# Optimization experiments

Hardware: AMD Instinct MI355X
Metric: run time of the kernel (lower is better)

The kernel has to match this reference:

```python
"""One hybrid streaming-encoder layer with parallel head groups (Hymba-style).

Inputs:  x (BATCH, SEQ, D_MODEL) float32 residual stream,
         c (BATCH, D_MODEL) float32 per-sequence conditioning vector,
         positions (BATCH, SEQ) int32 absolute stream positions (used by rotary),
         plus all learned parameters (stacked with a leading DEPTH axis).
Output:  (BATCH, SEQ, D_MODEL).

Per layer:
  adaLN(c) -> shift/scale/gate for the mixer and channel sub-layers
  mixer:   h = RMSNorm(x)*(1+scale)+shift; one combined input projection whose columns
           are split between (A) multi-head latent attention (low-rank q / kv latents,
           decoupled rotary key, QK-norm, chunk-causal dense attention) and (B) chunked
           attention over a 9-chunk key band with clipped relative-position bias and
           QK-norm; head-group outputs concatenated -> one output projection -> gated residual
  channel: h = RMSNorm(x)*(1+scale)+shift; gated MLP with causal depthwise conv (width 3)
           between up-projection and SiLU gate -> gated residual
"""
import jax, jax.numpy as jnp
from jax import lax

D_MODEL = 1024
BATCH = 16
SEQ = 2048
DEPTH = 1

CHUNK = 64
LEFT_CHUNKS = 8
BAND = (LEFT_CHUNKS + 1) * CHUNK
Q_BLOCK = 128
MLA_HEADS = 8
MLA_Q_RANK = 256
MLA_KV_RANK = 128
MLA_NOPE = 64
MLA_ROPE = 32
MLA_QK = MLA_NOPE + MLA_ROPE
MLA_V = 64
ROPE_THETA = 10000.0
CA_HEADS = 8
CA_HEAD_DIM = 64
REL_CLIP = 128
D_MIX = MLA_HEADS * MLA_V + CA_HEADS * CA_HEAD_DIM
D_IN = MLA_Q_RANK + MLA_KV_RANK + MLA_ROPE + 3 * CA_HEADS * CA_HEAD_DIM
D_FF = 2816
CONV_WIDTH = 3
N_MOD = 6
EPS = 1e-6
NEG_INF = -1e30


def rmsnorm(x, g):
    xf = x.astype(jnp.float32)
    y = xf * lax.rsqrt(jnp.mean(xf * xf, axis=-1, keepdims=True) + EPS)
    return (y * g.astype(jnp.float32)).astype(x.dtype)


def modulate(h, shift, scale):
    return h * (1 + scale[:, None, :]) + shift[:, None, :]


def rope(x, positions):
    half = x.shape[-1] // 2
    inv = jnp.power(ROPE_THETA, -jnp.arange(half, dtype=jnp.float32) / half)
    ang = positions.astype(jnp.float32)[..., None] * inv
    cos = jnp.cos(ang)[:, :, None, :]
    sin = jnp.sin(ang)[:, :, None, :]
    xf = x.astype(jnp.float32)
    x1, x2 = xf[..., :half], xf[..., half:]
    out = jnp.concatenate([x1 * cos - x2 * sin, x2 * cos + x1 * sin], axis=-1)
    return out.astype(x.dtype)


def mla_attention(q, k, v):
    B, S, H, Dq = q.shape
    nqb = S // Q_BLOCK
    scale = Dq ** -0.5
    key_chunk = jnp.arange(S) // CHUNK
    qb = q.reshape(B, nqb, Q_BLOCK, H, Dq).swapaxes(0, 1)

    def block(args):
        qi, i = args
        s = jnp.einsum('bqhd,bkhd->bhqk', qi, k,
                       preferred_element_type=jnp.float32) * scale
        q_chunk = (i * Q_BLOCK + jnp.arange(Q_BLOCK)) // CHUNK
        mask = key_chunk[None, :] <= q_chunk[:, None]
        s = jnp.where(mask[None, None], s, NEG_INF)
        p = jax.nn.softmax(s, axis=-1).astype(v.dtype)
        return jnp.einsum('bhqk,bkhd->bqhd', p, v)

    o = lax.map(block, (qb, jnp.arange(nqb)))
    return o.swapaxes(0, 1).reshape(B, S, H * v.shape[-1])


def chunk_attention(q, k, v, rel_bias):
    B, S, H, D = q.shape
    nc = S // CHUNK
    pad = LEFT_CHUNKS * CHUNK
    scale = D ** -0.5
    k_pad = jnp.pad(k, ((0, 0), (pad, 0), (0, 0), (0, 0)))
    v_pad = jnp.pad(v, ((0, 0), (pad, 0), (0, 0), (0, 0)))
    qi = jnp.arange(CHUNK)
    kj = jnp.arange(BAND)
    rel = (pad + qi[:, None]) - kj[None, :]
    bias = rel_bias[:, jnp.clip(rel, -REL_CLIP, REL_CLIP) + REL_CLIP].astype(jnp.float32)
    qc = q.reshape(B, nc, CHUNK, H, D).swapaxes(0, 1)

    def one_chunk(args):
        qch, ci = args
        kb = lax.dynamic_slice_in_dim(k_pad, ci * CHUNK, BAND, axis=1)
        vb = lax.dynamic_slice_in_dim(v_pad, ci * CHUNK, BAND, axis=1)
        s = jnp.einsum('bqhd,bkhd->bhqk', qch, kb,
                       preferred_element_type=jnp.float32) * scale + bias[None]
        valid = kj >= (LEFT_CHUNKS - ci) * CHUNK
        s = jnp.where(valid[None, None, None, :], s, NEG_INF)
        p = jax.nn.softmax(s, axis=-1).astype(vb.dtype)
        return jnp.einsum('bhqk,bkhd->bqhd', p, vb)

    o = lax.map(one_chunk, (qc, jnp.arange(nc)))
    return o.swapaxes(0, 1).reshape(B, S, H * D)


def causal_dwconv(u, w, b):
    S = u.shape[1]
    up = jnp.pad(u, ((0, 0), (CONV_WIDTH - 1, 0), (0, 0)))
    out = up[:, 0:S] * w[0]
    for j in range(1, CONV_WIDTH):
        out = out + up[:, j:j + S] * w[j]
    return out + b


def setup_inputs(seed: int = 0) -> dict:
    key = jax.random.key(seed)
    ks = jax.random.split(key, 24)
    f32 = jnp.float32

    def nrm(k, shape, fan_in):
        return jax.random.normal(k, shape, f32) * (fan_in ** -0.5)

    def gain(k, shape):
        return 1.0 + 0.05 * jax.random.normal(k, shape, f32)

    L = DEPTH
    x = jax.random.normal(ks[0], (BATCH, SEQ, D_MODEL), f32)
    c = jax.random.normal(ks[1], (BATCH, D_MODEL), f32)
    offsets = jax.random.randint(ks[2], (BATCH, 1), 0, 4096, dtype=jnp.int32)
    positions = (offsets + jnp.arange(SEQ, dtype=jnp.int32)[None, :]).astype(jnp.int32)
    return {
        "x": x,
        "c": c,
        "positions": positions,
        "w_ada": nrm(ks[3], (L, D_MODEL, N_MOD * D_MODEL), D_MODEL),
        "b_ada": 0.02 * jax.random.normal(ks[4], (L, N_MOD * D_MODEL), f32),
        "g_attn_norm": gain(ks[5], (L, D_MODEL)),
        "w_in": nrm(ks[6], (L, D_MODEL, D_IN), D_MODEL),
        "g_q_latent": gain(ks[7], (L, MLA_Q_RANK)),
        "g_kv_latent": gain(ks[8], (L, MLA_KV_RANK)),
        "w_q_up": nrm(ks[9], (L, MLA_Q_RANK, MLA_HEADS * MLA_QK), MLA_Q_RANK),
        "w_kv_up": nrm(ks[10], (L, MLA_KV_RANK, MLA_HEADS * (MLA_NOPE + MLA_V)), MLA_KV_RANK),
        "g_mla_q": gain(ks[11], (L, MLA_QK)),
        "g_mla_k": gain(ks[12], (L, MLA_QK)),
        "g_ca_q": gain(ks[13], (L, CA_HEAD_DIM)),
        "g_ca_k": gain(ks[14], (L, CA_HEAD_DIM)),
        "rel_bias": 0.5 * jax.random.normal(ks[15], (L, CA_HEADS, 2 * REL_CLIP + 1), f32),
        "w_out": nrm(ks[16], (L, D_MIX, D_MODEL), D_MIX),
        "g_mlp_norm": gain(ks[17], (L, D_MODEL)),
        "w_up": nrm(ks[18], (L, D_MODEL, 2 * D_FF), D_MODEL),
        "conv_w": nrm(ks[19], (L, CONV_WIDTH, 2 * D_FF), CONV_WIDTH),
        "conv_b": 0.02 * jax.random.normal(ks[20], (L, 2 * D_FF), f32),
        "w_down": nrm(ks[21], (L, D_FF, D_MODEL), D_FF),
    }


def reference(x, c, positions, w_ada, b_ada, g_attn_norm, w_in, g_q_latent, g_kv_latent,
              w_q_up, w_kv_up, g_mla_q, g_mla_k, g_ca_q, g_ca_k, rel_bias, w_out,
              g_mlp_norm, w_up, conv_w, conv_b, w_down):
    B, S, _ = x.shape
    split_pts = [MLA_Q_RANK, MLA_Q_RANK + MLA_KV_RANK, MLA_Q_RANK + MLA_KV_RANK + MLA_ROPE]
    for l in range(DEPTH):
        mod = jnp.dot(jax.nn.silu(c), w_ada[l]) + b_ada[l]
        sh_a, sc_a, g_a, sh_m, sc_m, g_m = jnp.split(mod, N_MOD, axis=-1)

        h = modulate(rmsnorm(x, g_attn_norm[l]), sh_a, sc_a)
        proj = jnp.dot(h, w_in[l])
        q_lat, kv_lat, k_rope, ca_qkv = jnp.split(proj, split_pts, axis=-1)

        q = jnp.dot(rmsnorm(q_lat, g_q_latent[l]), w_q_up[l]).reshape(B, S, MLA_HEADS, MLA_QK)
        kv = jnp.dot(rmsnorm(kv_lat, g_kv_latent[l]), w_kv_up[l]).reshape(B, S, MLA_HEADS, MLA_NOPE + MLA_V)
        k_nope, v = kv[..., :MLA_NOPE], kv[..., MLA_NOPE:]
        k = jnp.concatenate(
            [k_nope, jnp.broadcast_to(k_rope[:, :, None, :], (B, S, MLA_HEADS, MLA_ROPE))], axis=-1)
        q = rmsnorm(q, g_mla_q[l])
        k = rmsnorm(k, g_mla_k[l])
        q = jnp.concatenate([q[..., :MLA_NOPE], rope(q[..., MLA_NOPE:], positions)], axis=-1)
        k = jnp.concatenate([k[..., :MLA_NOPE], rope(k[..., MLA_NOPE:], positions)], axis=-1)
        o_mla = mla_attention(q, k, v)

        ca = ca_qkv.reshape(B, S, 3, CA_HEADS, CA_HEAD_DIM)
        cq = rmsnorm(ca[:, :, 0], g_ca_q[l])
        ck = rmsnorm(ca[:, :, 1], g_ca_k[l])
        cv = ca[:, :, 2]
        o_ca = chunk_attention(cq, ck, cv, rel_bias[l])

        mixed = jnp.dot(jnp.concatenate([o_mla, o_ca], axis=-1), w_out[l])
        x = x + g_a[:, None, :] * mixed

        h = modulate(rmsnorm(x, g_mlp_norm[l]), sh_m, sc_m)
        u = causal_dwconv(jnp.dot(h, w_up[l]), conv_w[l], conv_b[l])
        gate, val = jnp.split(u, 2, axis=-1)
        x = x + g_m[:, None, :] * jnp.dot(jax.nn.silu(gate) * val, w_down[l])
    return x
```

## Files before the change

### kernel.hip

```cpp
#include <hip/hip_runtime.h>
#include <cstdio>
#include <cstdint>

#define LAS __attribute__((address_space(3)))
#define GAS __attribute__((address_space(1)))
typedef unsigned short bf16_t;
typedef short bf16x8 __attribute__((ext_vector_type(8)));
typedef short s16x4 __attribute__((ext_vector_type(4)));
typedef float f32x2 __attribute__((ext_vector_type(2)));
typedef float f32x4 __attribute__((ext_vector_type(4)));
typedef float f32x16 __attribute__((ext_vector_type(16)));
typedef unsigned u32x2 __attribute__((ext_vector_type(2)));
typedef unsigned u32x4 __attribute__((ext_vector_type(4)));
typedef __bf16 bf16x2_t __attribute__((ext_vector_type(2)));

#ifndef MK_N_LAUNCHES
#define MK_N_LAUNCHES 1
#endif

constexpr int BATCH = 16, SEQ = 2048, DM = 1024, MTOK = BATCH * SEQ;
constexpr int NMOD = 6 * DM;
constexpr int DFF = 2816, DFF2 = 5632;
constexpr float EPS = 1e-6f;
constexpr float LOG2E = 1.4426950408889634f;
// ... 40 lines not shown
    const size_t hstep = (size_t)HALF * K * 2;
    const size_t tstep = 2 * hstep;
    const unsigned ldsw = (unsigned)wid * 1024u;
    const int aoff = lds_byte(wr * 64 + fr, fq * 8), boff = lds_byte(wc * 32 + fr, fq * 8);
#define PG8_SA(b, h) (((b) * 2 + (h)) * HTB)
#define PG8_SB(b, h) ((4 + (b) * 2 + (h)) * HTB)
#define PG8_STAGE(bufoff, gbase, voff) do { _Pragma("unroll") for (int _i = 0; _i < 2; ++_i) \
        __builtin_amdgcn_global_load_lds((const unsigned*)((const char*)(gbase) + (voff)[_i]), (LAS unsigned*)(lds + (bufoff) + ldsw + _i * 8192), 16, 0, 0); } while (0)
#define PG8_LDA(dst, b, h) do { _Pragma("unroll") for (int m = 0; m < 4; ++m) _Pragma("unroll") for (int k = 0; k < 2; ++k) dst[m][k] = *(const LAS bf16x8*)(lds + PG8_SA(b, h) + aoff + m * 2048 + k * 1024); } while (0)
#define PG8_LDB(dst, b, h) do { _Pragma("unroll") for (int n = 0; n < 2; ++n) _Pragma("unroll") for (int k = 0; k < 2; ++k) dst[n][k] = *(const LAS bf16x8*)(lds + PG8_SB(b, h) + boff + n * 2048 + k * 1024); } while (0)
#define PG8_MMA(ai, bj, At, Bt) do { __builtin_amdgcn_s_setprio(1); _Pragma("unroll") for (int m = 0; m < 4; ++m) _Pragma("unroll") for (int n = 0; n < 2; ++n) _Pragma("unroll") for (int k = 0; k < 2; ++k) \
        acc[ai][bj][m][n] = __builtin_amdgcn_mfma_f32_16x16x32_bf16(Bt[n][k], At[m][k], acc[ai][bj][m][n], 0, 0, 0); __builtin_amdgcn_s_setprio(0); } while (0)
#define PG8_WAIT_V(n) asm volatile("s_waitcnt vmcnt(" #n ")" ::: "memory")
#define PG8_WAIT_L(n) asm volatile("s_waitcnt lgkmcnt(" #n ")" ::: "memory")
#define PG8_BAR __builtin_amdgcn_s_barrier()
#define PG8_SCHED __builtin_amdgcn_sched_barrier(0)
    Unit cur, nxt; int ui = 0;
    if (!S.next(0, cur)) return;
    f32x4 acc[2][2][4][2];
#pragma unroll
    for (int a = 0; a < 2; ++a)
#pragma unroll
        for (int b = 0; b < 2; ++b)
#pragma unroll
            for (int m = 0; m < 4; ++m)
#pragma unroll
                for (int n = 0; n < 2; ++n) acc[a][b][m][n] = (f32x4){0.f, 0.f, 0.f, 0.f};
    bf16x8 At[4][2], B0[2][2], B1[2][2];
    const char* cA = (const char*)(cur.pn < g.nsplit ? g.A : g.A2) + (size_t)cur.pm * tstep; const char* cB = (const char*)g.Bt + (size_t)cur.pn * tstep;
    PG8_STAGE(PG8_SB(0, 0), cB, voffB); PG8_STAGE(PG8_SB(0, 1), cB + hstep, voffB); PG8_STAGE(PG8_SA(0, 0), cA, voffA); PG8_STAGE(PG8_SA(0, 1), cA + hstep, voffA);
    if (wr == 1) PG8_BAR;
    PG8_WAIT_V(2); PG8_BAR;
    PG8_STAGE(PG8_SB(1, 0), cB + kstep, voffB); PG8_STAGE(PG8_SA(1, 0), cA + kstep, voffA); PG8_STAGE(PG8_SB(1, 1), cB + hstep + kstep, voffB);
    PG8_WAIT_V(6); PG8_BAR;
    for (;;) {
        const bool has_next = S.next(ui + 1, nxt);
        const char* nA = has_next ? (const char*)(nxt.pn < g.nsplit ? g.A : g.A2) + (size_t)nxt.pm * tstep : cA; const char* nB = has_next ? (const char*)g.Bt + (size_t)nxt.pn * tstep : cB;
        for (int t = 0; t < nt; t += 2) {
            const bool last = (t == nt - 2);
            const char* a1 = cA + (size_t)(t + 1) * kstep;
            const char* a2 = last ? nA : cA + (size_t)(t + 2) * kstep; const char* b2 = last ? nB : cB + (size_t)(t + 2) * kstep;
            const char* a3 = a2 + kstep; const char* b3 = b2 + kstep;
            PG8_LDB(B0, 0, 0); PG8_LDB(B1, 0, 1); PG8_SCHED; PG8_LDA(At, 0, 0); PG8_STAGE(PG8_SA(1, 1), a1 + hstep, voffA);
            PG8_WAIT_V(8); PG8_WAIT_L(0); PG8_BAR; PG8_MMA(0, 0, At, B0); PG8_MMA(0, 1, At, B1); PG8_BAR; PG8_SCHED;
            PG8_LDA(At, 0, 1); PG8_STAGE(PG8_SB(0, 0), b2, voffB); PG8_STAGE(PG8_SB(0, 1), b2 + hstep, voffB); PG8_STAGE(PG8_SA(0, 0), a2, voffA);
            PG8_WAIT_V(8); PG8_WAIT_L(0); PG8_BAR; PG8_MMA(1, 0, At, B0); PG8_MMA(1, 1, At, B1); PG8_BAR; PG8_SCHED;
            PG8_LDB(B0, 1, 0); PG8_LDB(B1, 1, 1); PG8_SCHED; PG8_LDA(At, 1, 0); PG8_STAGE(PG8_SA(0, 1), a2 + hstep, voffA);
            PG8_WAIT_V(8); PG8_WAIT_L(0); PG8_BAR; PG8_MMA(0, 0, At, B0); PG8_MMA(0, 1, At, B1); PG8_BAR; PG8_SCHED;
            PG8_LDA(At, 1, 1); PG8_STAGE(PG8_SB(1, 0), b3, voffB); PG8_STAGE(PG8_SB(1, 1), b3 + hstep, voffB); PG8_STAGE(PG8_SA(1, 0), a3, voffA);
            PG8_WAIT_V(8); PG8_WAIT_L(0); PG8_BAR; PG8_MMA(1, 0, At, B0); PG8_MMA(1, 1, At, B1); PG8_BAR; PG8_SCHED;
        }
        if (wr == 0) PG8_BAR;
        E(acc, cur, wr, wc, fr, fq, xl);
        if (!has_next) break;
#pragma unroll
        for (int a = 0; a < 2; ++a)
#pragma unroll
            for (int b = 0; b < 2; ++b)
#pragma unroll
                for (int m = 0; m < 4; ++m)
#pragma unroll
                    for (int n = 0; n < 2; ++n) acc[a][b][m][n] = (f32x4){0.f, 0.f, 0.f, 0.f};
        cur = nxt; cA = nA; cB = nB; ++ui;
        if (wr == 1) PG8_BAR;
    }
    PG8_WAIT_V(0);
    PG8_BAR;
#undef PG8_SA
#undef PG8_SB
#undef PG8_STAGE
#undef PG8_LDA
#undef PG8_LDB
#undef PG8_MMA
#undef PG8_WAIT_V
#undef PG8_WAIT_L
#undef PG8_BAR
#undef PG8_SCHED
}
}
using pg8::Unit;

constexpr size_t MiB = 1u << 20;
constexpr size_t WS_CTL = 0, CTL_ZERO_BYTES = 64 * 1024;
constexpr size_t WS_MOD = 1 * MiB;
constexpr size_t WS_COS = 2 * MiB, WS_SIN = 4 * MiB;
constexpr size_t WS_KR = 6 * MiB;
constexpr size_t WS_SSR = 10 * MiB;
constexpr size_t WS_WIN = 11 * MiB;
constexpr size_t WS_WQUP = 15 * MiB;
constexpr size_t WS_WKVUP = WS_WQUP + 512 * 1024;
constexpr size_t WS_WOUT = 16 * MiB;
constexpr size_t WS_WUP = 18 * MiB;
constexpr size_t WS_WDOWN = 29 * MiB;
constexpr size_t WS_XN = 36 * MiB;
constexpr size_t WS_QLN = 100 * MiB, WS_KVLN = 116 * MiB;
constexpr size_t WS_CQ = 132 * MiB, WS_CK = 164 * MiB, WS_CV = 196 * MiB;
constexpr size_t WS_QM = 228 * MiB, WS_KM = 276 * MiB;
constexpr size_t WS_VM = 324 * MiB;
constexpr size_t WS_OM = WS_XN;
constexpr size_t WS_ACT = 100 * MiB;
constexpr size_t WS_X1 = 276 * MiB;
constexpr size_t WS_RAW4 = 404 * MiB;
constexpr size_t WS_END = 448 * MiB;
static_assert(WS_ACT + (size_t)MTOK * DFF * 2 <= WS_X1 && WS_X1 + (size_t)MTOK * DM * 4 <= WS_RAW4 && WS_RAW4 + (size_t)512 * 4 * DFF2 * 4 <= WS_END, "overlay map");
constexpr int CW_BAR = 1024;


struct EpiIn {
    static constexpr bool APERM = false;
    unsigned char* ws; const float *g_ql, *g_kvl, *g_caq, *g_cak;
    __device__ __forceinline__ void operator()(const f32x4 (&acc)[2][2][4][2], const Unit& u, int wr, int wc, int fr, int fq, LAS float* red) const {
        asm volatile("" : "+v"(fr), "+v"(fq), "+s"(wr), "+s"(wc));
        const int rl0 = wr * 64 + fr; const size_t row0 = (size_t)u.pm * 256 + rl0; const int pn = u.pn;
        bf16_t* const QLN = (bf16_t*)(ws + WS_QLN); bf16_t* const KVLN = (bf16_t*)(ws + WS_KVLN); bf16_t* const CQ = (bf16_t*)(ws + WS_CQ); bf16_t* const CK = (bf16_t*)(ws + WS_CK); bf16_t* const CV = (bf16_t*)(ws + WS_CV);
        float* const KR = (float*)(ws + WS_KR); float* const SSR = (float*)(ws + WS_SSR);
        if (pn >= 6) {
            bf16_t* base = CV + (pn - 6) * 256 + wc * 32 + 8 * fq;
#pragma unroll
            for (int ai = 0; ai < 2; ++ai)
#pragma unroll
                for (int m = 0; m < 4; ++m) { bf16_t* rp = base + (row0 + ai * 128 + m * 16) * 512;
#pragma unroll
                    for (int bj = 0; bj < 2; ++bj) *(u32x4*)(rp + bj * 128) = pack8(acc[ai][bj][m][0], acc[ai][bj][m][1]); }
        } else if (pn >= 2) {
            const bool isq = pn < 4; const int head = 4 * ((pn - 2) & 1) + wc; const float* g = isq ? g_caq : g_cak; const float sc = isq ? C2_CA : 1.0f;
            f32x4 gv[2][2];
#pragma unroll
            for (int bj = 0; bj < 2; ++bj)
#pragma unroll
                for (int n = 0; n < 2; ++n) gv[bj][n] = *(const f32x4*)(g + 32 * bj + 8 * fq + 4 * n) * sc;
            bf16_t* base = (isq ? CQ : CK) + head * 64 + 8 * fq;
#pragma unroll
            for (int ai = 0; ai < 2; ++ai)
#pragma unroll
                for (int m = 0; m < 4; ++m) {
                    float ss = (dot4(acc[ai][0][m][0]) + dot4(acc[ai][0][m][1])) + (dot4(acc[ai][1][m][0]) + dot4(acc[ai][1][m][1]));
                    ss += __shfl_xor(ss, 16); ss += __shfl_xor(ss, 32);
                    const float r = rsqrtf(ss * (1.0f / 64.0f) + EPS);
                    bf16_t* rp = base + (row0 + ai * 128 + m * 16) * 512;
#pragma unroll
                    for (int bj = 0; bj < 2; ++bj) *(u32x4*)(rp + bj * 32) = pack8(acc[ai][bj][m][0] * r * gv[bj][0], acc[ai][bj][m][1] * r * gv[bj][1]);
                }
        } else if (pn == 0) {
#pragma unroll
            for (int ai = 0; ai < 2; ++ai)
#pragma unroll
                for (int m = 0; m < 4; ++m) {
                    float ss = (dot4(acc[ai][0][m][0]) + dot4(acc[ai][0][m][1])) + (dot4(acc[ai][1][m][0]) + dot4(acc[ai][1][m][1]));
                    ss += __shfl_xor(ss, 16); ss += __shfl_xor(ss, 32);
                    if (fq == 0) red[(ai * 128 + m * 16 + rl0) * 8 + wc] = ss;
                }
            LDS_BARRIER();
            f32x4 gv[2][2];
#pragma unroll
            for (int bj = 0; bj < 2; ++bj)
#pragma unroll
                for (int n = 0; n < 2; ++n) gv[bj][n] = *(const f32x4*)(g_ql + 128 * bj + 32 * wc + 8 * fq + 4 * n);
            bf16_t* base = QLN + wc * 32 + 8 * fq;
#pragma unroll
            for (int ai = 0; ai < 2; ++ai)
#pragma unroll
                for (int m = 0; m < 4; ++m) {
                    const f32x4 t = *(const LAS f32x4*)(red + (ai * 128 + m * 16 + rl0) * 8);
                    const float r = rsqrtf(((t[0] + t[1]) + (t[2] + t[3])) * (1.0f / 256.0f) + EPS);
                    bf16_t* rp = base + (row0 + ai * 128 + m * 16) * 256;
#pragma unroll
                    for (int bj = 0; bj < 2; ++bj) *(u32x4*)(rp + bj * 128) = pack8(acc[ai][bj][m][0] * r * gv[bj][0], acc[ai][bj][m][1] * r * gv[bj][1]);
                }
        } else {
#pragma unroll
            for (int ai = 0; ai < 2; ++ai)
#pragma unroll
                for (int m = 0; m < 4; ++m) {
                    float ss = dot4(acc[ai][0][m][0]) + dot4(acc[ai][0][m][1]);
                    ss += __shfl_xor(ss, 16); ss += __shfl_xor(ss, 32);
                    if (fq == 0) red[(ai * 128 + m * 16 + rl0) * 8 + wc] = ss;
                }
            LDS_BARRIER();
            f32x4 gv[2];
#pragma unroll
            for (int n = 0; n < 2; ++n) gv[n] = *(const f32x4*)(g_kvl + 32 * wc + 8 * fq + 4 * n);
            bf16_t* base = KVLN + wc * 32 + 8 * fq;
#pragma unroll
            for (int ai = 0; ai < 2; ++ai)
#pragma unroll
                for (int m = 0; m < 4; ++m) {
// ... 80 lines not shown
#pragma unroll
            for (int ai = 0; ai < 2; ++ai)
#pragma unroll
                for (int m = 0; m < 4; ++m)
#pragma unroll
                    for (int bj = 0; bj < 2; ++bj) {
                        float ss = dot4(acc[ai][bj][m][0]) + dot4(acc[ai][bj][m][1]);
                        ss += __shfl_xor(ss, 16); ss += __shfl_xor(ss, 32);
                        if (fq == 0) red[(ai * 128 + m * 16 + rl0) * 8 + bj * 2 + wc] = ss;
                    }
        }
        LDS_BARRIER();
        if (wc < 2) {
            const f32x4 g0 = *(const f32x4*)(g + 32 * wc + 8 * fq), g1 = *(const f32x4*)(g + 32 * wc + 8 * fq + 4);
#pragma unroll
            for (int ai = 0; ai < 2; ++ai)
#pragma unroll
                for (int m = 0; m < 4; ++m) {
                    const size_t row = row0 + ai * 128 + m * 16;
                    const float ssr = SSR[row];
                    const f32x4 t = *(const LAS f32x4*)(red + (ai * 128 + m * 16 + rl0) * 8);
#pragma unroll
                    for (int bj = 0; bj < 2; ++bj) {
                        const float rk = rsqrtf((t[2 * bj] + t[2 * bj + 1] + ssr) * (1.0f / 96.0f) + EPS);
                        *(u32x4*)(KM + row * 768 + (2 * u.pn + bj) * 96 + 32 * wc + 8 * fq) = pack8(acc[ai][bj][m][0] * rk * g0, acc[ai][bj][m][1] * rk * g1);
                    }
                    asm volatile("" ::: "memory");
                }
        } else {
            const int bj0 = wc - 2, h0 = 2 * u.pn + bj0;
            const f32x4 g0 = *(const f32x4*)(g + 64 + 4 * fq), g1 = *(const f32x4*)(g + 80 + 4 * fq);
#pragma unroll
            for (int ai = 0; ai < 2; ++ai)
#pragma unroll
                for (int m = 0; m < 4; ++m) {
                    const size_t row = row0 + ai * 128 + m * 16;
#pragma unroll
                    for (int bj = 0; bj < 2; ++bj) *(u32x4*)(VM + row * 512 + (2 * u.pn + bj) * 64 + 32 * (wc - 2) + 8 * fq) = pack8(acc[ai][bj][m][0], acc[ai][bj][m][1]);
                    const f32x2 t = *(const LAS f32x2*)(red + (ai * 128 + m * 16 + rl0) * 8 + 2 * bj0);
                    const float rk = rsqrtf((t[0] + t[1] + SSR[row]) * (1.0f / 96.0f) + EPS);
                    const f32x4 cs = *(const f32x4*)(cosT + row * 16 + 4 * fq), sn = *(const f32x4*)(sinT + row * 16 + 4 * fq);
                    const f32x4 x1 = *(const f32x4*)(KR + row * 32 + 4 * fq) * rk * g0, x2 = *(const f32x4*)(KR + row * 32 + 16 + 4 * fq) * rk * g1;
                    bf16_t* hp = KM + row * 768 + h0 * 96;
                    *(u32x2*)(hp + 64 + 4 * fq) = pack4(x1 * cs - x2 * sn); *(u32x2*)(hp + 80 + 4 * fq) = pack4(x2 * cs + x1 * sn);
                    asm volatile("" ::: "memory");
                }
        }
    }
};

struct EpiQKV {
    static constexpr bool APERM = false;
    EpiQ q; EpiKV kv;
    __device__ __forceinline__ void operator()(const f32x4 (&acc)[2][2][4][2], const Unit& u, int wr, int wc, int fr, int fq, LAS float* red) const {
        if (u.pn < 4) q(acc, u, wr, wc, fr, fq, red);
        else { Unit v; v.pm = u.pm; v.pn = u.pn - 4; kv(acc, v, wr, wc, fr, fq, red); }
    }
};

template <bool NT> struct EpiRes {
    static constexpr bool APERM = false;
    const float* base; float* out; const float* gate;
    __device__ __forceinline__ void operator()(const f32x4 (&acc)[2][2][4][2], const Unit& u, int wr, int wc, int fr, int fq, LAS float* red) const {
        asm volatile("" : "+v"(fr), "+v"(fq), "+s"(wr), "+s"(wc));
        const int b = u.pm >> 3; const int col0 = u.pn * 256 + wc * 32 + 8 * fq;
        f32x4 gv[2][2];
#pragma unroll
        for (int bj = 0; bj < 2; ++bj)
#pragma unroll
            for (int n = 0; n < 2; ++n) gv[bj][n] = *(const f32x4*)(gate + (size_t)b * NMOD + col0 + 128 * bj + 4 * n);
#pragma unroll
        for (int ai = 0; ai < 2; ++ai)
#pragma unroll
            for (int m = 0; m < 4; ++m) {
                const size_t off = ((size_t)u.pm * 256 + ai * 128 + wr * 64 + m * 16 + fr) * DM + col0;
#pragma unroll
                for (int bj = 0; bj < 2; ++bj)
#pragma unroll
                    for (int n = 0; n < 2; ++n) { const f32x4* sp = (const f32x4*)(base + off + 128 * bj + 4 * n); f32x4* dp = (f32x4*)(out + off + 128 * bj + 4 * n);
                        if (NT) { const f32x4 xs = __builtin_nontemporal_load(sp); __builtin_nontemporal_store(xs + gv[bj][n] * acc[ai][bj][m][n], dp); }
                        else { const f32x4 xs = *sp; *dp = xs + gv[bj][n] * acc[ai][bj][m][n]; } }
                if (m & 1) asm volatile("" ::: "memory");
            }
    }
};

__device__ __forceinline__ float dpp_shr1(float v) { return __builtin_bit_cast(float, __builtin_amdgcn_update_dpp(0, __builtin_bit_cast(int, v), 0x111, 0xF, 0xF, false)); }
__device__ __forceinline__ f32x4 dpp_shr1(f32x4 v) { f32x4 r; r[0] = dpp_shr1(v[0]); r[1] = dpp_shr1(v[1]); r[2] = dpp_shr1(v[2]); r[3] = dpp_shr1(v[3]); return r; }
struct EpiUp {
    static constexpr bool APERM = true;
    unsigned char* ws; const float *cw, *cb;
    __device__ __forceinline__ void operator()(const f32x4 (&acc)[2][2][4][2], const Unit& u, int wr, int wc, int fr, int fq, LAS float* red) const {
        asm volatile("" : "+v"(fr), "+v"(fq), "+s"(wr), "+s"(wc));
        const int j = u.pn; const int cc0 = 32 * wc + 8 * fq;
        bf16_t* const ACT = (bf16_t*)(ws + WS_ACT); float* const RAW4 = (float*)(ws + WS_RAW4);
#pragma unroll
        for (int n = 0; n < 2; ++n) {
            const int gcol = 128 * j + cc0 + 4 * n, vcol = DFF + gcol;
            const f32x4 wg0 = *(const f32x4*)(cw + gcol), wg1 = *(const f32x4*)(cw + DFF2 + gcol), wg2 = *(const f32x4*)(cw + 2 * DFF2 + gcol), bg = *(const f32x4*)(cb + gcol);
            const f32x4 wv0 = *(const f32x4*)(cw + vcol), wv1 = *(const f32x4*)(cw + DFF2 + vcol), wv2 = *(const f32x4*)(cw + 2 * DFF2 + vcol), bv = *(const f32x4*)(cb + vcol);
#pragma unroll
            for (int ai = 0; ai < 2; ++ai) {
                const size_t blk = (size_t)u.pm * 4 + 2 * ai + wr;
                const f32x4 g2s = dpp_shr1(acc[ai][0][2][n]), g3s = dpp_shr1(acc[ai][0][3][n]), v2s = dpp_shr1(acc[ai][1][2][n]), v3s = dpp_shr1(acc[ai][1][3][n]);
#pragma unroll
                for (int m = 0; m < 4; ++m) {
                    const f32x4 gr = acc[ai][0][m][n], vr = acc[ai][1][m][n];
                    const f32x4 gp1 = m == 0 ? g3s : acc[ai][0][m - 1 < 0 ? 0 : m - 1][n], gp2 = m == 0 ? g2s : (m == 1 ? g3s : acc[ai][0][m - 2 < 0 ? 0 : m - 2][n]);
                    const f32x4 vp1 = m == 0 ? v3s : acc[ai][1][m - 1 < 0 ? 0 : m - 1][n], vp2 = m == 0 ? v2s : (m == 1 ? v3s : acc[ai][1][m - 2 < 0 ? 0 : m - 2][n]);
                    const f32x4 G = wg0 * gp2 + wg1 * gp1 + wg2 * gr + bg, V = wv0 * vp2 + wv1 * vp1 + wv2 * vr + bv;
                    f32x4 a;
#pragma unroll
                    for (int e = 0; e < 4; ++e) a[e] = G[e] * __builtin_amdgcn_rcpf(1.0f + __builtin_amdgcn_exp2f(-LOG2E * G[e])) * V[e];
                    const size_t row = blk * 64 + 4 * fr + m;
                    if (m >= 2 || fr > 0) *(u32x2*)(ACT + row * DFF + 128 * j + cc0 + 4 * n) = pack4(a);
                    if (m < 2 && fr == 0) { float* rp = RAW4 + (blk * 4 + m) * DFF2 + 256 * j + cc0 + 4 * n; *(f32x4*)rp = gr; *(f32x4*)(rp + 128) = vr; }
                    if (m >= 2 && fr == 15) { float* rp = RAW4 + (blk * 4 + m) * DFF2 + 256 * j + cc0 + 4 * n; *(f32x4*)rp = gr; *(f32x4*)(rp + 128) = vr; }
                }
            }
        }
    }
};

namespace att {
__device__ __forceinline__ int crow(int r, int hi) { return (r & 3) + 8 * (r >> 2) + 4 * hi; }
__device__ __forceinline__ void glds16(const void* gsrc, unsigned lds_dst) { unsigned keep;
    asm volatile("s_mov_b32 %0, m0\n\ts_mov_b32 m0, %2\n\ts_nop 0\n\tglobal_load_lds_dwordx4 %1, off\n\ts_mov_b32 m0, %0" : "=&s"(keep) : "v"(gsrc), "s"(lds_dst) : "memory"); }
__device__ __forceinline__ float max3f(float a, float b, float c) { float r; asm("v_max3_f32 %0, %1, %2, %3" : "=v"(r) : "v"(a), "v"(b), "v"(c)); return r; }
__device__ __forceinline__ float rowmax(const f32x16& p0, const f32x16& p1) {
    float a = max3f(p0[0], p0[1], p1[0]), b = max3f(p0[2], p0[3], p1[1]); a = max3f(a, p1[2], p1[3]);
#pragma unroll
    for (int r = 4; r < 16; r += 4) { a = max3f(a, p0[r], p0[r + 1]); b = max3f(b, p0[r + 2], p0[r + 3]); a = max3f(a, p1[r], p1[r + 1]); b = max3f(b, p1[r + 2], p1[r + 3]); }
    const float m = fmaxf(a, b);
    auto rr = __builtin_amdgcn_permlane32_swap(__float_as_uint(m), __float_as_uint(m), false, false);
    return fmaxf(__uint_as_float(rr[0]), __uint_as_float(rr[1]));
}
typedef short v4i16_t __attribute__((ext_vector_type(4)));
__device__ __forceinline__ s16x4 vtr(const LAS unsigned char* p) { return __builtin_bit_cast(s16x4, __builtin_amdgcn_ds_read_tr16_b64_v4i16((LAS v4i16_t*)p)); }
__device__ __forceinline__ void pv(f32x16* o, const LAS unsigned char* vp, bf16x8 pa0, bf16x8 pa1, bf16x8 pa2, bf16x8 pa3) {
#pragma unroll
    for (int d0 = 0; d0 < 2; ++d0) { s16x4 lo[4], hi[4];
        __builtin_amdgcn_sched_barrier(0);
#pragma unroll
        for (int ks = 0; ks < 4; ++ks) { lo[ks] = vtr(vp + d0 * 4096 + ks * 1024); hi[ks] = vtr(vp + d0 * 4096 + ks * 1024 + 512); }
#define PK(k) (bf16x8){lo[k][0], lo[k][1], lo[k][2], lo[k][3], hi[k][0], hi[k][1], hi[k][2], hi[k][3]}
        o[d0] = __builtin_amdgcn_mfma_f32_32x32x16_bf16(pa0, PK(0), o[d0], 0, 0, 0);
        o[d0] = __builtin_amdgcn_mfma_f32_32x32x16_bf16(pa1, PK(1), o[d0], 0, 0, 0);
        o[d0] = __builtin_amdgcn_mfma_f32_32x32x16_bf16(pa2, PK(2), o[d0], 0, 0, 0);
        o[d0] = __builtin_amdgcn_mfma_f32_32x32x16_bf16(pa3, PK(3), o[d0], 0, 0, 0);
#undef PK
    }
}
constexpr int NSLOT = 4;
constexpr int ATT_LDS_BYTES = 3 * 12288 + 3 * 8192 + 8 * 256 + 8 * 4096 + 2048;

template <int DQK, bool CA, int THR>
__device__ __forceinline__ void attn_unit(int tid, int b, int h, int u, const bf16_t* Q, const bf16_t* K, const bf16_t* V, bf16_t* O, const float* relb, LAS unsigned char* shm) {
    constexpr int ND = DQK / 16, NG = 2 * ND, NCH = DQK / 8, KSLOT = NCH * 1024, VSLOT = 8192, NS = 3;
    constexpr int NPK = (DQK == 96) ? 2 : 1, NP = NPK + 1;
    constexpr int LDS_K = 0, LDS_V = NS * KSLOT, LDS_WS = LDS_V + NS * VSLOT, LDS_OST = LDS_WS + 8 * 256, LDS_TAB = LDS_OST + 8 * 4096;
    constexpr int LDQ = CA ? 512 : 768, LDV = 512, LDO = 1024, OCOL = CA ? 512 : 0;
    const int lane = tid & 63, r32 = lane & 31, hi = lane >> 5; const int wid = __builtin_amdgcn_readfirstlane(tid >> 6);
    const long rowbase = (long)b * SEQ; const int q0 = u * 256;
    const bf16_t* Qw = Q + (rowbase + q0 + wid * 32) * LDQ + h * DQK;
    const unsigned lds0 = (unsigned)(uintptr_t)shm;
    LAS float* wsf = (LAS float*)(shm + LDS_WS) + wid * 64;
// ... 309 lines not shown
        f32x4 v[4]; float s = 0.f;
#pragma unroll
        for (int j = 0; j < 4; ++j) { v[j] = xr[64 * j]; s += dot4(v[j]); }
        const float r = rsqrtf(wave_sum(s) * (1.0f / DM) + EPS);
        const f32x4* gp = (const f32x4*)g + F.lane; const f32x4* shp = (const f32x4*)(MOD + (size_t)b * NMOD + shift_off) + F.lane; const f32x4* scp = (const f32x4*)(MOD + (size_t)b * NMOD + scale_off) + F.lane;
        u32x2* o8 = (u32x2*)(out + (size_t)m * DM) + F.lane;
#pragma unroll
        for (int j = 0; j < 4; ++j) { const f32x4 y = v[j] * r * gp[64 * j] * (scp[64 * j] + 1.0f) + shp[64 * j]; o8[64 * j] = pack4(y); }
    }
}
__device__ __forceinline__ void conv_fixup(Frame& F, const Args& args) {
    const float* RAW4 = (const float*)(F.ws + WS_RAW4); bf16_t* ACT = (bf16_t*)(F.ws + WS_ACT);
    const int gt = F.vcu * (NWAVES * 64) + F.tid, NT = F.G * NWAVES * 64;
    for (int idx = gt; idx < 512 * DFF; idx += NT) {
        const int blk = idx / DFF, c = idx - blk * DFF, j = c >> 7, cc = c & 127;
        const bool first = (blk & 31) == 0;
        float o[2][2];
#pragma unroll
        for (int half = 0; half < 2; ++half) {
            const int tcol = 256 * j + 128 * half + cc, ocol = half * DFF + c;
            const float w0 = ARGF(19)[ocol], w1 = ARGF(19)[DFF2 + ocol], w2 = ARGF(19)[2 * DFF2 + ocol], bb = ARGF(20)[ocol];
            const float pm2 = first ? 0.f : RAW4[((size_t)(blk - 1) * 4 + 2) * DFF2 + tcol], pm1 = first ? 0.f : RAW4[((size_t)(blk - 1) * 4 + 3) * DFF2 + tcol];
            const float r0 = RAW4[((size_t)blk * 4 + 0) * DFF2 + tcol], r1 = RAW4[((size_t)blk * 4 + 1) * DFF2 + tcol];
            o[half][0] = w0 * pm2 + w1 * pm1 + w2 * r0 + bb; o[half][1] = w0 * pm1 + w1 * r0 + w2 * r1 + bb;
        }
#pragma unroll
        for (int rr = 0; rr < 2; ++rr) { const float G = o[0][rr], a = G / (1.0f + __expf(-G)) * o[1][rr];
            ACT[((size_t)blk * 64 + rr) * DFF + c] = (bf16_t)(cvtpk(a, 0.f) & 0xffffu); }
    }
}

__global__ void __launch_bounds__(NWAVES * 64, 2) fwd_kernel(Args args) {
    extern __shared__ __attribute__((aligned(16))) unsigned char lds_raw[];
    Frame F;
    F.lds = (LAS unsigned char*)lds_raw; F.xl = (LAS float*)(F.lds + XL_OFF);
    F.tid = threadIdx.x; F.lane = F.tid & 63; F.wave = __builtin_amdgcn_readfirstlane(F.tid >> 6);
    F.G = gridDim.x; { const int bx = blockIdx.x; F.vcu = (F.G % 8 == 0) ? (bx % 8) * (F.G / 8) + bx / 8 : bx; }
    F.ws = args.ws;
    unsigned char* ws = args.ws;
    for (int u = F.tid; u < (LDS_BYTES - LDSCTL_OFF) / 4; u += NWAVES * 64) ((LAS unsigned*)(F.lds + LDSCTL_OFF))[u] = 0u;
    __syncthreads();
    XcdBarrier bar; bar.bar = (unsigned*)(ws + WS_CTL) + CW_BAR; bar.x = 0; bar.st = nullptr;
    if (N_LAUNCHES == 1) bar = xcd_barrier_post((unsigned*)(ws + WS_CTL) + CW_BAR, (volatile LAS unsigned*)(F.lds + MISC_OFF) + 8);
#define GRID_BAR() do { if (N_LAUNCHES == 1) xcd_barrier(bar); } while (0)
    const int lo = args.ph_lo, hi = args.ph_hi;
#ifndef PH_MASK
#define PH_MASK 0x3ff
#endif
#define IN(k) (((PH_MASK >> (k)) & 1) && lo <= (k) && (k) < hi)
#define BOTH(k) (IN(k) && IN((k) + 1))
    float* MOD = (float*)(ws + WS_MOD);
    bf16_t* XN = (bf16_t*)(ws + WS_XN);

#define REFRESH_TID() do { int t_ = threadIdx.x; asm volatile("" : "+v"(t_)); t_ &= 511; F.tid = t_; F.lane = t_ & 63; } while (0)
    if (IN(0)) { REFRESH_TID(); p0_mod(F, args); if (BOTH(0)) GRID_BAR(); }
    if (IN(1)) { REFRESH_TID(); p0_prologue(F, args); norm_rows(F, ARGF(0), ARGF(5), 0, DM, XN); if (BOTH(1)) GRID_BAR(); }
    if (IN(2)) {
        pg8::Gemm g{XN, (const bf16_t*)(ws + WS_WIN), MTOK, 2048, 1024, nullptr, 1 << 30}; pg8::StaticOrder S; S.init(MTOK, 2048, F.G, (int)blockIdx.x);
        EpiIn E{ws, ARGF(7), ARGF(8), ARGF(13), ARGF(14)};
        pg8::gemm_phase(F.lds, F.xl, g, S, E);
        if (BOTH(2)) GRID_BAR();
    }
    if (IN(3)) {
        pg8::Gemm g{(const bf16_t*)(ws + WS_QLN), (const bf16_t*)(ws + WS_WQUP), MTOK, 2048, 256, (const bf16_t*)(ws + WS_KVLN), 4}; pg8::StaticOrder S; S.init(MTOK, 2048, F.G, (int)blockIdx.x);
        EpiQKV E{EpiQ{ws, ARGF(11)}, EpiKV{ws, ARGF(12)}};
        pg8::gemm_phase(F.lds, F.xl, g, S, E);
        if (BOTH(3)) GRID_BAR();
    }
    if (IN(4)) {
        bf16_t* OM = (bf16_t*)(ws + WS_OM);
        int atid = threadIdx.x; asm volatile("" : "+v"(atid)); atid &= 511;
        for (int i = 0; ; ++i) {
            int kind, bh, qb;
            if (F.G == 256) { if (i >= 8) break; bh = F.vcu >> 1; const int par = F.vcu & 1;
                if (i < 4) { kind = 0; const int s = 2 * par + (i >> 1); qb = (i & 1) ? 7 - s : s; } else { kind = 1; qb = 2 * (i - 4) + par; } }
            else { const int j = F.vcu + i * F.G; if (j >= 2048) break; kind = j >> 10; bh = (j & 1023) >> 3; qb = j & 7; }
            if (kind == 0) att::attn_unit<96, false, 8>(atid, bh >> 3, bh & 7, qb, (const bf16_t*)(ws + WS_QM), (const bf16_t*)(ws + WS_KM), (const bf16_t*)(ws + WS_VM), OM, nullptr, F.lds);
            else att::attn_unit<64, true, 8>(atid, bh >> 3, bh & 7, qb, (const bf16_t*)(ws + WS_CQ), (const bf16_t*)(ws + WS_CK), (const bf16_t*)(ws + WS_CV), OM, ARGF(15), F.lds);
        }
        if (BOTH(4)) GRID_BAR();
    }
    if (IN(5)) {
        pg8::Gemm g{(const bf16_t*)(ws + WS_OM), (const bf16_t*)(ws + WS_WOUT), MTOK, 1024, 1024, nullptr, 1 << 30}; pg8::StaticOrder S; S.init(MTOK, 1024, F.G, (int)blockIdx.x);
        EpiRes<false> E{ARGF(0), (float*)(ws + WS_X1), MOD + 2 * DM};
        pg8::gemm_phase(F.lds, F.xl, g, S, E);
        if (BOTH(5)) GRID_BAR();
    }
    if (IN(6)) { REFRESH_TID(); norm_rows(F, (const float*)(ws + WS_X1), ARGF(17), 3 * DM, 4 * DM, XN); if (BOTH(6)) GRID_BAR(); }
    if (IN(7)) {
        pg8::Gemm g{XN, (const bf16_t*)(ws + WS_WUP), MTOK, DFF2, 1024, nullptr, 1 << 30}; pg8::StaticOrder S; S.init(MTOK, DFF2, F.G, (int)blockIdx.x);
        EpiUp E{ws, ARGF(19), ARGF(20)};
        pg8::gemm_phase(F.lds, F.xl, g, S, E);
        if (BOTH(7)) GRID_BAR();
    }
    if (IN(8)) { REFRESH_TID(); conv_fixup(F, args); if (BOTH(8)) GRID_BAR(); }
    if (IN(9)) {
        pg8::Gemm g{(const bf16_t*)(ws + WS_ACT), (const bf16_t*)(ws + WS_WDOWN), MTOK, 1024, DFF, nullptr, 1 << 30}; pg8::StaticOrder S; S.init(MTOK, 1024, F.G, (int)blockIdx.x);
        EpiRes<false> E{(const float*)(ws + WS_X1), args.out, MOD + 5 * DM};
        pg8::gemm_phase(F.lds, F.xl, g, S, E);
    }
#undef IN
#undef BOTH
}

extern "C" void kernel_launch(void* const* d_in, const int* in_sizes, int n_in, void* d_out, int out_size, void* d_ws, size_t ws_size, hipStream_t stream) {
    static int grid = 0;
    if (grid == 0) {
        if (n_in != 22 || in_sizes[0] != MTOK * DM || out_size != MTOK * DM || ws_size < WS_END) {
            fprintf(stderr, "kernel_launch: unexpected shapes (n_in %d, in0 %d, out %d, ws %zu); nothing launched\n", n_in, n_in > 0 ? in_sizes[0] : -1, out_size, ws_size); grid = -1; return; }
        int dev = 0, cus = 0, per_cu = 0;
        if (hipGetDevice(&dev) != hipSuccess || hipDeviceGetAttribute(&cus, hipDeviceAttributeMultiprocessorCount, dev) != hipSuccess) { grid = -1; return; }
        if (hipFuncSetAttribute((const void*)fwd_kernel, hipFuncAttributeMaxDynamicSharedMemorySize, LDS_BYTES) != hipSuccess) { fprintf(stderr, "kernel_launch: hipFuncSetAttribute failed\n"); grid = -1; return; }
        if (hipOccupancyMaxActiveBlocksPerMultiprocessor(&per_cu, (const void*)fwd_kernel, NWAVES * 64, LDS_BYTES) != hipSuccess || per_cu < 1)
            fprintf(stderr, "kernel_launch: note: occupancy query reports %d workgroups per CU\n", per_cu);
        (void)hipGetLastError();
        grid = cus;
    }
    if (grid < 0) return;
    Args a{};
    for (int i = 0; i < 22; ++i) a.in[i] = d_in[i];
    a.out = (float*)d_out; a.ws = (unsigned char*)d_ws;
#ifndef PROBE_DUP
#define PROBE_DUP -1
#endif
    const int nl = (PROBE_DUP >= 0) ? 2 : N_LAUNCHES;
    for (int li = 0; li < nl; ++li) {
        if (hipMemsetAsync((char*)d_ws + WS_CTL, 0, CTL_ZERO_BYTES, stream) != hipSuccess) { fprintf(stderr, "kernel_launch: memset failed\n"); return; }
        a.ph_lo = (N_LAUNCHES == 1) ? 0 : li; a.ph_hi = (N_LAUNCHES == 1) ? NPHASE : li + 1; a.li = li;
        if (PROBE_DUP >= 0) { a.ph_lo = li == 0 ? 0 : PROBE_DUP; a.ph_hi = li == 0 ? PROBE_DUP + 1 : NPHASE; }
        hipLaunchKernelGGL(fwd_kernel, dim3(grid), dim3(NWAVES * 64), LDS_BYTES, stream, a);
        const hipError_t le = hipPeekAtLastError();
        if (le != hipSuccess) { fprintf(stderr, "kernel_launch: launch %d failed: %s\n", li, hipGetErrorName(le)); break; }
    }
}
```

Before: 1.219 ms.

## Fuse channel RMSNorm+modulate into output-projection residual epilogue via cross-tile partial sums

The output-projection GEMM epilogue now computes the residual update, writes X1, and accumulates per-row sum-of-squares partials. It exchanges these with the other three column tiles of the same rows through global atomic slots with spin-waiting. It then writes the normalized, modulated bf16 MLP input directly, eliminating the separate norm_rows phase and its grid barrier when the grid is 256 workgroups. This removes one full pass over the fp32 residual plus a barrier. The risks are spin-waits that deadlock or stall if the co-resident tiles are not scheduled together, and an extra memset.

```diff
diff --git a/kernel.hip b/kernel.hip
--- a/kernel.hip
+++ b/kernel.hip
@@ -146,6 +146,7 @@
 
 constexpr size_t MiB = 1u << 20;
 constexpr size_t WS_CTL = 0, CTL_ZERO_BYTES = 64 * 1024;
+constexpr size_t WS_PART = 35 * (1u << 20), PART_BYTES = (size_t)32768 * 4 * 8;
 constexpr size_t WS_MOD = 1 * MiB;
 constexpr size_t WS_COS = 2 * MiB, WS_SIN = 4 * MiB;
 constexpr size_t WS_KR = 6 * MiB;
@@ -165,7 +166,8 @@
 constexpr size_t WS_ACT = 100 * MiB;
 constexpr size_t WS_X1 = 276 * MiB;
 constexpr size_t WS_RAW4 = 404 * MiB;
-constexpr size_t WS_END = 448 * MiB;
+constexpr size_t WS_H2 = 448 * MiB;
+constexpr size_t WS_END = 512 * MiB;
 static_assert(WS_ACT + (size_t)MTOK * DFF * 2 <= WS_X1 && WS_X1 + (size_t)MTOK * DM * 4 <= WS_RAW4 && WS_RAW4 + (size_t)512 * 4 * DFF2 * 4 <= WS_END, "overlay map");
 constexpr int CW_BAR = 1024;
 
@@ -412,6 +414,68 @@
                         else { const f32x4 xs = *sp; *dp = xs + gv[bj][n] * acc[ai][bj][m][n]; } }
                 if (m & 1) asm volatile("" ::: "memory");
             }
+    }
+};
+
+struct EpiResNorm {
+    static constexpr bool APERM = false;
+    const float* base; unsigned char* ws; const float* gate; const float* gn;
+    __device__ __forceinline__ void operator()(f32x4 (&acc)[2][2][4][2], const Unit& u, int wr, int wc, int fr, int fq, LAS float* red) const {
+        asm volatile("" : "+v"(fr), "+v"(fq), "+s"(wr), "+s"(wc));
+        const int b = u.pm >> 3; const int col0 = u.pn * 256 + wc * 32 + 8 * fq; const int rl0 = wr * 64 + fr;
+        float* const X1 = (float*)(ws + WS_X1); bf16_t* const H2 = (bf16_t*)(ws + WS_H2); const float* const MOD = (const float*)(ws + WS_MOD);
+        {
+            f32x4 gv[2][2];
+#pragma unroll
+            for (int bj = 0; bj < 2; ++bj)
+#pragma unroll
+                for (int n = 0; n < 2; ++n) gv[bj][n] = *(const f32x4*)(gate + (size_t)b * NMOD + col0 + 128 * bj + 4 * n);
+#pragma unroll
+            for (int ai = 0; ai < 2; ++ai)
+#pragma unroll
+                for (int m = 0; m < 4; ++m) {
+                    const size_t off = ((size_t)u.pm * 256 + ai * 128 + m * 16 + rl0) * DM + col0; float ss = 0.f;
+#pragma unroll
+                    for (int bj = 0; bj < 2; ++bj)
+#pragma unroll
+                        for (int n = 0; n < 2; ++n) { const f32x4 xs = *(const f32x4*)(base + off + 128 * bj + 4 * n); const f32x4 v = xs + gv[bj][n] * acc[ai][bj][m][n]; acc[ai][bj][m][n] = v; *(f32x4*)(X1 + off + 128 * bj + 4 * n) = v; ss += dot4(v); }
+                    ss += __shfl_xor(ss, 16); ss += __shfl_xor(ss, 32);
+                    if (fq == 0) red[(ai * 128 + m * 16 + rl0) * 8 + wc] = ss;
+                    if (m & 1) asm volatile("" ::: "memory");
+                }
+        }
+        LDS_BARRIER();
+        const int tid = threadIdx.x;
+        if (tid < 256) {
+            const f32x4 t = *(const LAS f32x4*)(red + tid * 8);
+            const float mine = (t[0] + t[1]) + (t[2] + t[3]);
+            unsigned long long* slot = (unsigned long long*)(ws + WS_PART) + ((size_t)u.pm * 256 + tid) * 4;
+            __hip_atomic_store(slot + u.pn, (1ull << 32) | (unsigned long long)__float_as_uint(mine), __ATOMIC_RELAXED, __HIP_MEMORY_SCOPE_AGENT);
+            float tot = mine;
+#pragma unroll
+            for (int k = 1; k < 4; ++k) { const int pk = (u.pn + k) & 3; unsigned long long w; unsigned sp = 0;
+                for (;;) { w = __hip_atomic_load(slot + pk, __ATOMIC_RELAXED, __HIP_MEMORY_SCOPE_AGENT); if ((unsigned)(w >> 32) == 1u || ++sp > (1u << 22)) break; __builtin_amdgcn_s_sleep(1); }
+                tot += __uint_as_float((unsigned)w); }
+            red[tid * 8 + 4] = rsqrtf(tot * (1.0f / DM) + EPS);
+        }
+        LDS_BARRIER();
+        {
+            f32x4 Gv[2][2], Sv[2][2];
+#pragma unroll
+            for (int bj = 0; bj < 2; ++bj)
+#pragma unroll
+                for (int n = 0; n < 2; ++n) { const int c = col0 + 128 * bj + 4 * n;
+                    Gv[bj][n] = *(const f32x4*)(gn + c) * (*(const f32x4*)(MOD + (size_t)b * NMOD + 4 * DM + c) + 1.0f); Sv[bj][n] = *(const f32x4*)(MOD + (size_t)b * NMOD + 3 * DM + c); }
+#pragma unroll
+            for (int ai = 0; ai < 2; ++ai)
+#pragma unroll
+                for (int m = 0; m < 4; ++m) {
+                    const float r = red[(ai * 128 + m * 16 + rl0) * 8 + 4];
+                    bf16_t* rp = H2 + ((size_t)u.pm * 256 + ai * 128 + m * 16 + rl0) * DM + col0;
+#pragma unroll
+                    for (int bj = 0; bj < 2; ++bj) *(u32x4*)(rp + 128 * bj) = pack8(acc[ai][bj][m][0] * r * Gv[bj][0] + Sv[bj][0], acc[ai][bj][m][1] * r * Gv[bj][1] + Sv[bj][1]);
+                }
+        }
     }
 };
 
@@ -887,13 +951,13 @@
     }
     if (IN(5)) {
         pg8::Gemm g{(const bf16_t*)(ws + WS_OM), (const bf16_t*)(ws + WS_WOUT), MTOK, 1024, 1024, nullptr, 1 << 30}; pg8::StaticOrder S; S.init(MTOK, 1024, F.G, (int)blockIdx.x);
-        EpiRes<false> E{ARGF(0), (float*)(ws + WS_X1), MOD + 2 * DM};
-        pg8::gemm_phase(F.lds, F.xl, g, S, E);
+        if (F.G == 256) { EpiResNorm E{ARGF(0), ws, MOD + 2 * DM, ARGF(17)}; pg8::gemm_phase(F.lds, F.xl, g, S, E); }
+        else { EpiRes<false> E{ARGF(0), (float*)(ws + WS_X1), MOD + 2 * DM}; pg8::gemm_phase(F.lds, F.xl, g, S, E); }
         if (BOTH(5)) GRID_BAR();
     }
-    if (IN(6)) { REFRESH_TID(); norm_rows(F, (const float*)(ws + WS_X1), ARGF(17), 3 * DM, 4 * DM, XN); if (BOTH(6)) GRID_BAR(); }
+    if (IN(6)) { if (F.G != 256) { REFRESH_TID(); norm_rows(F, (const float*)(ws + WS_X1), ARGF(17), 3 * DM, 4 * DM, (bf16_t*)(ws + WS_H2)); if (BOTH(6)) GRID_BAR(); } }
     if (IN(7)) {
-        pg8::Gemm g{XN, (const bf16_t*)(ws + WS_WUP), MTOK, DFF2, 1024, nullptr, 1 << 30}; pg8::StaticOrder S; S.init(MTOK, DFF2, F.G, (int)blockIdx.x);
+        pg8::Gemm g{(const bf16_t*)(ws + WS_H2), (const bf16_t*)(ws + WS_WUP), MTOK, DFF2, 1024, nullptr, 1 << 30}; pg8::StaticOrder S; S.init(MTOK, DFF2, F.G, (int)blockIdx.x);
         EpiUp E{ws, ARGF(19), ARGF(20)};
         pg8::gemm_phase(F.lds, F.xl, g, S, E);
         if (BOTH(7)) GRID_BAR();
@@ -930,6 +994,7 @@
 #endif
     const int nl = (PROBE_DUP >= 0) ? 2 : N_LAUNCHES;
     for (int li = 0; li < nl; ++li) {
+        if (li == 0 && hipMemsetAsync((char*)d_ws + WS_PART, 0, PART_BYTES, stream) != hipSuccess) { fprintf(stderr, "kernel_launch: memset failed\n"); return; }
         if (hipMemsetAsync((char*)d_ws + WS_CTL, 0, CTL_ZERO_BYTES, stream) != hipSuccess) { fprintf(stderr, "kernel_launch: memset failed\n"); return; }
         a.ph_lo = (N_LAUNCHES == 1) ? 0 : li; a.ph_hi = (N_LAUNCHES == 1) ? NPHASE : li + 1; a.li = li;
         if (PROBE_DUP >= 0) { a.ph_lo = li == 0 ? 0 : PROBE_DUP; a.ph_hi = li == 0 ? PROBE_DUP + 1 : NPHASE; }
```

Result: faster. 1.189 ms (-2.4%).
